# Kernel tuning notes

Hardware: AMD Instinct MI355X
Metric: run time of the kernel (lower is better)

The kernel has to match this reference:

```python
"""Hybrid bidirectional encoder trunk: DEPTH post-norm (DeepNorm) layers with parallel head groups.

Each layer:
  proj = h @ W_in  (one combined projection; columns split into q | k | v of the differential
                    attention group and u of the Fourier group)
  a = DiffAttn(q, k, v) with symmetric ALiBi, per-head RMSNorm, (1 - lambda_init) scale
  f = per-channel-group Re(DFT2 over (positions, group channels))(u) followed by a per-group linear map
  h = LayerNorm(alpha * h + concat(a, f) @ W_o)
  h = LayerNorm(alpha * h + SwiGLU(h))
Inputs: x (BATCH, SEQ, D_MODEL) float32 plus per-layer parameters stacked on a leading DEPTH axis.
Output: (BATCH, SEQ, D_MODEL).
"""
import math
import jax, jax.numpy as jnp
from jax import lax

D_MODEL = 1024
BATCH = 8
SEQ = 4096
DEPTH = 2

MIX_WIDTH = D_MODEL
ATT_WIDTH = MIX_WIDTH // 2
FOURIER_WIDTH = MIX_WIDTH - ATT_WIDTH
N_HEADS = 8
HEAD_DIM = ATT_WIDTH // (2 * N_HEADS)
V_HEAD_DIM = 2 * HEAD_DIM
N_FGROUPS = 4
FGROUP_DIM = FOURIER_WIDTH // N_FGROUPS
IN_COLS = 3 * ATT_WIDTH + FOURIER_WIDTH
D_FF = ((8 * D_MODEL + 3 * 256 - 1) // (3 * 256)) * 256
Q_BLOCK = 128
LN_EPS = 1e-5
SUBLN_EPS = 1e-5
ALPHA = (2.0 * DEPTH) ** 0.25
BETA = (8.0 * DEPTH) ** -0.25
LAMBDA_STD = 0.1


def layer_norm(x, g, b):
    x32 = x.astype(jnp.float32)
    mu = jnp.mean(x32, axis=-1, keepdims=True)
    var = jnp.mean(jnp.square(x32 - mu), axis=-1, keepdims=True)
    return ((x32 - mu) * lax.rsqrt(var + LN_EPS) * g + b).astype(x.dtype)


def lambda_init_fn(layer_idx):
    return 0.8 - 0.6 * math.exp(-0.3 * layer_idx)


def diff_attention(q, k, v, lam, lam_init, subln_g):
    B, S = q.shape[0], q.shape[1]
    nb = S // Q_BLOCK
    slopes = jnp.exp2(-8.0 * jnp.arange(1, N_HEADS + 1, dtype=jnp.float32) / N_HEADS)
    kpos = jnp.arange(S, dtype=jnp.float32)
    scale = HEAD_DIM ** -0.5
    qb = q.reshape(B, nb, Q_BLOCK, N_HEADS, 2, HEAD_DIM).transpose(1, 0, 2, 3, 4, 5)
    starts = jnp.arange(nb, dtype=jnp.float32) * Q_BLOCK

    def block(args):
        qi, start = args
        s = jnp.einsum('bqhcd,bkhcd->bhcqk', qi, k).astype(jnp.float32) * scale
        qpos = start + jnp.arange(Q_BLOCK, dtype=jnp.float32)
        dist = jnp.abs(qpos[:, None] - kpos[None, :])
        s = s - slopes[:, None, None, None] * dist[None, None]
        p = jax.nn.softmax(s, axis=-1)
        a = p[:, :, 0] - lam * p[:, :, 1]
        o = jnp.einsum('bhqk,bkhd->bqhd', a.astype(v.dtype), v).astype(jnp.float32)
        o = o * lax.rsqrt(jnp.mean(jnp.square(o), axis=-1, keepdims=True) + SUBLN_EPS)
        o = o * subln_g * (1.0 - lam_init)
        return o.astype(v.dtype)

    out = lax.map(block, (qb, starts))
    return out.transpose(1, 0, 2, 3, 4).reshape(B, S, N_HEADS * V_HEAD_DIM)


def fourier_mix(u, w_f, b_f):
    B, S = u.shape[0], u.shape[1]
    ug = u.reshape(B, S, N_FGROUPS, FGROUP_DIM).astype(jnp.float32)
    f = jnp.fft.fft(ug, axis=3, norm='ortho')
    f = jnp.fft.fft(f, axis=1, norm='ortho').real.astype(u.dtype)
    y = jnp.einsum('bsgc,gcd->bsgd', f, w_f)
    return y.reshape(B, S, FOURIER_WIDTH) + b_f


def swiglu(h, w_gu, w_down):
    gu = jnp.einsum('bsd,df->bsf', h, w_gu)
    g, up = gu[..., :D_FF], gu[..., D_FF:]
    return jnp.einsum('bsf,fd->bsd', jax.nn.silu(g) * up, w_down)


def setup_inputs(seed: int = 0) -> dict:
    key = jax.random.key(seed)
    ks = jax.random.split(key, 16)
    f32 = jnp.float32
    nrm = lambda k, shape: jax.random.normal(k, shape, f32)
    return {
        'x': nrm(ks[0], (BATCH, SEQ, D_MODEL)),
        'ln_in_g': 1.0 + 0.01 * nrm(ks[1], (D_MODEL,)),
        'ln_in_b': 0.01 * nrm(ks[2], (D_MODEL,)),
        'w_in': nrm(ks[3], (DEPTH, D_MODEL, IN_COLS)) * D_MODEL ** -0.5,
        'lam_params': LAMBDA_STD * nrm(ks[4], (DEPTH, 4, HEAD_DIM)),
        'subln_g': 1.0 + 0.01 * nrm(ks[5], (DEPTH, V_HEAD_DIM)),
        'w_f': nrm(ks[6], (DEPTH, N_FGROUPS, FGROUP_DIM, FGROUP_DIM)) * FGROUP_DIM ** -0.5,
        'b_f': 0.01 * nrm(ks[7], (DEPTH, FOURIER_WIDTH)),
        'w_o': nrm(ks[8], (DEPTH, MIX_WIDTH, D_MODEL)) * (MIX_WIDTH ** -0.5 * BETA),
        'ln1_g': 1.0 + 0.01 * nrm(ks[9], (DEPTH, D_MODEL)),
        'ln1_b': 0.01 * nrm(ks[10], (DEPTH, D_MODEL)),
        'w_gu': nrm(ks[11], (DEPTH, D_MODEL, 2 * D_FF)) * D_MODEL ** -0.5,
        'w_down': nrm(ks[12], (DEPTH, D_FF, D_MODEL)) * (D_FF ** -0.5 * BETA),
        'ln2_g': 1.0 + 0.01 * nrm(ks[13], (DEPTH, D_MODEL)),
        'ln2_b': 0.01 * nrm(ks[14], (DEPTH, D_MODEL)),
    }


def reference(x, ln_in_g, ln_in_b, w_in, lam_params, subln_g, w_f, b_f, w_o,
              ln1_g, ln1_b, w_gu, w_down, ln2_g, ln2_b):
    B, S = x.shape[0], x.shape[1]
    h = layer_norm(x, ln_in_g, ln_in_b)
    for l in range(DEPTH):
        lam_init = lambda_init_fn(l)
        proj = jnp.einsum('bsd,de->bse', h, w_in[l])
        q = proj[..., :ATT_WIDTH].reshape(B, S, N_HEADS, 2, HEAD_DIM)
        k = proj[..., ATT_WIDTH:2 * ATT_WIDTH].reshape(B, S, N_HEADS, 2, HEAD_DIM)
        v = proj[..., 2 * ATT_WIDTH:3 * ATT_WIDTH].reshape(B, S, N_HEADS, V_HEAD_DIM)
        u = proj[..., 3 * ATT_WIDTH:]
        lp = lam_params[l].astype(jnp.float32)
        lam = jnp.exp(jnp.sum(lp[0] * lp[1])) - jnp.exp(jnp.sum(lp[2] * lp[3])) + lam_init
        a = diff_attention(q, k, v, lam, lam_init, subln_g[l])
        f = fourier_mix(u, w_f[l], b_f[l])
        mix = jnp.einsum('bse,ed->bsd', jnp.concatenate([a, f], axis=-1), w_o[l])
        h = layer_norm(ALPHA * h + mix, ln1_g[l], ln1_b[l])
        h = layer_norm(ALPHA * h + swiglu(h, w_gu[l], w_down[l]), ln2_g[l], ln2_b[l])
    return h
```

## Files before the change

### kernel.hip

```cpp
#include <hip/hip_runtime.h>
#include <hip/hip_cooperative_groups.h>
#include <cstdio>
#include <cstdint>
namespace cg = cooperative_groups;
namespace pg8 {
#define PG8_LAS __attribute__((address_space(3)))
typedef unsigned short bf16_t;
typedef short bf16x8 __attribute__((ext_vector_type(8)));
typedef float f32x4 __attribute__((ext_vector_type(4)));
typedef unsigned u32x4 __attribute__((ext_vector_type(4)));
constexpr int BM = 256, BK = 64, HALF = 128, HTB = HALF * BK * 2  , STAGE_BYTES = 8 * HTB, NXCD = 8, WGM = 8;

__host__ __device__ __forceinline__ int lds_byte(int r, int c) { const int st = (r >> 4) * 2 + (c >> 5), rr = r & 15, cc = c & 31, ob = rr * 64 + cc * 2; return st * 1024 + (ob ^ (((ob >> 9) & 1) << 5)); }
__host__ __device__ __forceinline__ void stage_rc(int b, int& R, int& C) { const int st = b / 1024, sb = b % 1024, swz = sb ^ (((sb >> 9) & 1) << 5); R = (st >> 1) * 16 + swz / 64; C = (st & 1) * 32 + (swz % 64) / 2; }
__host__ __device__ __forceinline__ int perm32(int rho) { const int n = rho >> 4, i = rho & 15; return 8 * (i >> 2) + 4 * n + (i & 3); }

struct Unit { int pm, pn; };
struct Gemm { const bf16_t* A; const bf16_t* Bt; int M, N, K; };

struct StaticOrder {
    int nM, nN, nwg, G, c;
    __host__ __device__ void init(int M, int N, int G_, int c_) { nM = M / BM; nN = N / BM; nwg = nM * nN; G = G_; c = c_; }
    __host__ __device__ bool next(int i, Unit& u) const {
        const long L = (long)i * G + c; if (L >= nwg) return false;
// ... 80 lines not shown
                w.z = cvt_pk_bf16(sw(g1[0], u1[0]), sw(g1[1], u1[1])); w.w = cvt_pk_bf16(sw(g1[2], u1[2]), sw(g1[3], u1[3]));
                *(u32x4*)rowp = w; }
    }
};
struct EpiPre {
    static constexpr bool PERM = false, AFTER_DRAIN = false;
    const float* H; float* PRE; const float* bias; float alpha;
    __device__ __forceinline__ void operator()(const f32x4 (&acc)[2][2][4][2], const Unit& u, int wr, int wc, int fr, int fq) const {
        const int col0 = u.pn * BM + wc * 32 + 4 * fq;
#pragma unroll
        for (int ai = 0; ai < 2; ++ai)
#pragma unroll
            for (int m = 0; m < 4; ++m) { const size_t off = (size_t)(u.pm * BM + ai * HALF + wr * 64 + m * 16 + fr) * 1024 + col0;
#pragma unroll
                for (int bj = 0; bj < 2; ++bj)
#pragma unroll
                    for (int n = 0; n < 2; ++n) { const int cc = bj * HALF + n * 16;
                        const f32x4 hb = *(const f32x4*)(H + off + cc); f32x4 o = hb * alpha + acc[ai][bj][m][n];
                        if (bias) o += *(const f32x4*)(bias + col0 + cc);
                        *(f32x4*)(PRE + off + cc) = o; } }
    }
};
template <class Epi, class Sched, bool ALIGN_EPI = false, bool SP2 = false>
__device__ __forceinline__ void gemm_phase(PG8_LAS unsigned char* lds, const Gemm g, const Sched& S, const Epi& E) {
    int tid_ = threadIdx.x; asm volatile("" : "+v"(tid_));
    const int tid = tid_, wid = __builtin_amdgcn_readfirstlane(tid >> 6), lane = tid & 63, wr = wid >> 2, wc = wid & 3, fr = lane & 15, fq = lane >> 4;
    const int K = g.K, nt = K / BK;
    unsigned voffA[2], voffB[2];
#pragma unroll
    for (int i = 0; i < 2; ++i) { int R, C; stage_rc(tid * 16 + i * 8192, R, C); const int Rb = Epi::PERM ? ((R & ~31) + perm32(R & 31)) : R;
        voffA[i] = (unsigned)(R * K + C) * 2u; voffB[i] = (unsigned)(Rb * K + C) * 2u; }
    const size_t kstep = (size_t)(BK * 2);
    const size_t hstep = (size_t)HALF * K * 2;
    const size_t tstep = 2 * hstep;
    const unsigned ldsw = (unsigned)wid * 1024u;
    const int aoff = lds_byte(wr * 64 + fr, fq * 8), boff = lds_byte(wc * 32 + fr, fq * 8);
#define PG8_SA(b, h) (((b) * 2 + (h)) * HTB)
#define PG8_SB(b, h) ((4 + (b) * 2 + (h)) * HTB)
#define PG8_STAGE(bufoff, gbase, voff) do { _Pragma("unroll") for (int _i = 0; _i < 2; ++_i) \
        __builtin_amdgcn_global_load_lds((const unsigned*)((const char*)(gbase) + (voff)[_i]), (PG8_LAS unsigned*)(lds + (bufoff) + ldsw + _i * 8192), 16, 0, 0); } while (0)
#define PG8_LDA(dst, b, h) do { _Pragma("unroll") for (int m = 0; m < 4; ++m) _Pragma("unroll") for (int k = 0; k < 2; ++k) dst[m][k] = *(const PG8_LAS bf16x8*)(lds + PG8_SA(b, h) + aoff + m * 2048 + k * 1024); } while (0)
#define PG8_LDB(dst, b, h) do { _Pragma("unroll") for (int n = 0; n < 2; ++n) _Pragma("unroll") for (int k = 0; k < 2; ++k) dst[n][k] = *(const PG8_LAS bf16x8*)(lds + PG8_SB(b, h) + boff + n * 2048 + k * 1024); } while (0)
#define PG8_MMA(ai, bj, At, Bt) do { __builtin_amdgcn_s_setprio(1); _Pragma("unroll") for (int m = 0; m < 4; ++m) _Pragma("unroll") for (int n = 0; n < 2; ++n) _Pragma("unroll") for (int k = 0; k < 2; ++k) \
        acc[ai][bj][m][n] = __builtin_amdgcn_mfma_f32_16x16x32_bf16(Bt[n][k], At[m][k], acc[ai][bj][m][n], 0, 0, 0); __builtin_amdgcn_s_setprio(0); } while (0)
#define PG8_WAIT_V(n) asm volatile("s_waitcnt vmcnt(" #n ")" ::: "memory")
#define PG8_WAIT_L(n) asm volatile("s_waitcnt lgkmcnt(" #n ")" ::: "memory")
#define PG8_BAR __builtin_amdgcn_s_barrier()
#define PG8_SCHED __builtin_amdgcn_sched_barrier(0)
    Unit cur, nxt; int ui = 0;
// ... 204 lines not shown
    for (int r = 0; r < 16; ++r) { if (VAR == 3) { s[0][r] = s[0][r] * 0.5f; s[1][r] = s[1][r] * 0.5f; } else { s[0][r] = __builtin_amdgcn_exp2f(s[0][r]); s[1][r] = __builtin_amdgcn_exp2f(s[1][r]); } ra += s[0][r]; rb += s[1][r]; }
    lsum += ra + rb;
    }
    pf[0] = (u32x4){pg8::cvt_pk_bf16(s[0][0], s[0][1]), pg8::cvt_pk_bf16(s[0][2], s[0][3]), pg8::cvt_pk_bf16(s[0][4], s[0][5]), pg8::cvt_pk_bf16(s[0][6], s[0][7])};
    pf[1] = (u32x4){pg8::cvt_pk_bf16(s[0][8], s[0][9]), pg8::cvt_pk_bf16(s[0][10], s[0][11]), pg8::cvt_pk_bf16(s[0][12], s[0][13]), pg8::cvt_pk_bf16(s[0][14], s[0][15])};
    pf[2] = (u32x4){pg8::cvt_pk_bf16(s[1][0], s[1][1]), pg8::cvt_pk_bf16(s[1][2], s[1][3]), pg8::cvt_pk_bf16(s[1][4], s[1][5]), pg8::cvt_pk_bf16(s[1][6], s[1][7])};
    pf[3] = (u32x4){pg8::cvt_pk_bf16(s[1][8], s[1][9]), pg8::cvt_pk_bf16(s[1][10], s[1][11]), pg8::cvt_pk_bf16(s[1][12], s[1][13]), pg8::cvt_pk_bf16(s[1][14], s[1][15])};
}
#define ATT_VTR(dst, addr, off) asm volatile("ds_read_b64_tr_b16 %0, %1 offset:%2" : "=v"(dst) : "v"(addr), "i"(off))
__device__ __forceinline__ void attn_vload(s16x4 (&vlo)[8], s16x4 (&vhi)[8], unsigned va) {
    ATT_VTR(vlo[0], va, 0);    ATT_VTR(vhi[0], va, 512);  ATT_VTR(vlo[1], va, 1024); ATT_VTR(vhi[1], va, 1536);
    ATT_VTR(vlo[2], va, 2048); ATT_VTR(vhi[2], va, 2560); ATT_VTR(vlo[3], va, 3072); ATT_VTR(vhi[3], va, 3584);
    ATT_VTR(vlo[4], va, 4096); ATT_VTR(vhi[4], va, 4608); ATT_VTR(vlo[5], va, 5120); ATT_VTR(vhi[5], va, 5632);
    ATT_VTR(vlo[6], va, 6144); ATT_VTR(vhi[6], va, 6656); ATT_VTR(vlo[7], va, 7168); ATT_VTR(vhi[7], va, 7680);
}
__device__ __forceinline__ void attn_pv(f32x16 (&oc)[2], const u32x4 (&pf)[4], const s16x4 (&vlo)[8], const s16x4 (&vhi)[8]) {
#pragma unroll
    for (int d = 0; d < 2; ++d)
#pragma unroll
        for (int s4 = 0; s4 < 4; ++s4) { const s16x4 a = vlo[d * 4 + s4], b = vhi[d * 4 + s4]; const bf16x8 vf = (bf16x8){a[0], a[1], a[2], a[3], b[0], b[1], b[2], b[3]};
            oc[d] = __builtin_amdgcn_mfma_f32_32x32x16_bf16(vf, __builtin_bit_cast(bf16x8, pf[s4]), oc[d], 0, 0, 0); }
}
template <int VAR>
__device__ __forceinline__ void attn_unit(int b, int h, int qb, const bf16_t* QKV, bf16_t* AF, float lam, float oscale, const float* subg, const unsigned* kmax, LAS unsigned char* lds) {
    int tid_ = threadIdx.x; asm volatile("" : "+v"(tid_));
    const int tid = tid_, lane = tid & 63, r32 = lane & 31, hi = lane >> 5; const int wid = __builtin_amdgcn_readfirstlane(tid >> 6);
    const size_t rowbase = (size_t)b * SEQ; const int q0 = qb * 256 + wid * 32, tq = qb * 4;
    const float slope2 = __builtin_amdgcn_exp2f(-(float)(h + 1)) * 1.4426950408889634f;
    const int kkey = 8 * wid + (lane >> 3);
    const bf16_t* kg = QKV + (rowbase + kkey) * NQKV + 512 + h * 64 + (((lane & 7) ^ ((kkey >> 1) & 7)) << 3);
    const bf16_t* vg = QKV + (rowbase + 16 * (wid & 3) + 8 * (lane >> 5) + ((lane >> 2) & 7)) * NQKV + 1024 + h * 64 + 32 * (wid >> 2) + 8 * (lane & 3);
#define ATT_DMA_TILE(t, slot) do { __builtin_amdgcn_global_load_lds((const unsigned*)(kg + (size_t)(t) * 64 * NQKV), (LAS unsigned*)(lds + (slot) + wid * 1024), 16, 0, 0); \
                                   __builtin_amdgcn_global_load_lds((const unsigned*)(vg + (size_t)(t) * 64 * NQKV), (LAS unsigned*)(lds + (slot) + 8192 + wid * 1024), 16, 0, 0); } while (0)
    { const bf16_t* qg = kg - 512 + (size_t)(qb * 256) * NQKV;
#pragma unroll
      for (int p = 0; p < 4; ++p) __builtin_amdgcn_global_load_lds((const unsigned*)(qg + (size_t)p * 64 * NQKV), (LAS unsigned*)(lds + ATT_QOFF + p * 8192 + wid * 1024), 16, 0, 0); }
    ATT_DMA_TILE(tq, 0);
    const int kofA = r32 * 128 + ((hi ^ ((r32 >> 1) & 7)) << 4), kofB = kofA ^ 64;
    const LAS unsigned char* ql = lds + ATT_QOFF + wid * 4096;
    const int vrb = 8192 + ((lane >> 4) & 1) * 32 + (lane & 3) * 8 + (4 * hi + ((lane & 15) >> 2)) * 64;
    f32x16 o[2][2], cb0, sA[2], sB[2]; float mref = 0.f, lrow[2] = {0.f, 0.f};
#pragma unroll
    for (int d = 0; d < 2; ++d)
#pragma unroll
        for (int r = 0; r < 16; ++r) { o[0][d][r] = 0.f; o[1][d][r] = 0.f; }
    const float kb0 = (float)(4 * hi) - (float)(q0 + r32);
    const float step = -64.0f * slope2;
    asm volatile("s_waitcnt vmcnt(0)" ::: "memory");
    __syncthreads();
    int nL, nR;
    {
        const int qrow = tid >> 1, qc = tid & 1; float qs = 0.f;
#pragma unroll
        for (int ch = 0; ch < 4; ++ch) { const bf16x8 v = *(const LAS bf16x8*)(lds + ATT_QOFF + qrow * 128 + (((4 * qc + ch) ^ ((qrow >> 1) & 7)) << 4));
#pragma unroll
            for (int e = 0; e < 8; ++e) { const float f = __uint_as_float(((unsigned)(unsigned short)v[e]) << 16); qs += f * f; } }
#pragma unroll
        for (int of = 1; of < 64; of <<= 1) qs = __builtin_fmaxf(qs, __shfl_xor(qs, of));
        LAS float* red = (LAS float*)(lds + ATT_QOFF + 32768);
// ... 51 lines not shown
    }
    float inv[2];
#pragma unroll
    for (int c = 0; c < 2; ++c) { const float lt = lrow[c] + __shfl_xor(lrow[c], 32); inv[c] = 1.0f / lt; }
    const float w1 = lam * inv[1];
    float ss = 0.f;
#pragma unroll
    for (int d = 0; d < 2; ++d)
#pragma unroll
        for (int r = 0; r < 16; ++r) { const float v = o[0][d][r] * inv[0] - o[1][d][r] * w1; o[0][d][r] = v; ss += v * v; }
    ss += __shfl_xor(ss, 32);
    const float sc = oscale / sqrtf(ss * (1.0f / 64.0f) + SUBLN_EPS);
    bf16_t* orow = AF + (rowbase + q0 + r32) * 1024 + h * 64;
#pragma unroll
    for (int d = 0; d < 2; ++d)
#pragma unroll
        for (int g4 = 0; g4 < 4; ++g4) { const int dc = 32 * d + 8 * g4 + 4 * hi; const f32x4 gg = *(const f32x4*)(subg + dc);
            u32x2 w; w.x = pg8::cvt_pk_bf16(o[0][d][4 * g4] * sc * gg[0], o[0][d][4 * g4 + 1] * sc * gg[1]); w.y = pg8::cvt_pk_bf16(o[0][d][4 * g4 + 2] * sc * gg[2], o[0][d][4 * g4 + 3] * sc * gg[3]);
            *(u32x2*)(orow + dc) = w; }
    __syncthreads();
#undef ATT_DMA_TILE
}

#define RLX_AGENT __ATOMIC_RELAXED, __HIP_MEMORY_SCOPE_AGENT
constexpr int CW_KMAX = 1024;
constexpr int CW_BAR = 4096;
#define XB_TMO      128
#define XB_XCNT(j)  (256  + 64 * (j))
#define XB_XSUB(j)  (1280 + 64 * (j))
#define XB_XGEN(j)  (2304 + 64 * (j))
#define XB_TOP      3328
#define XB_TOPGEN   3392
#define XCD_BAR_WORDS 3456
#define XB_SPIN_CAP (1u << 18)

__device__ __forceinline__ unsigned xb_ld(unsigned* p)              { return __hip_atomic_load(p, __ATOMIC_RELAXED, __HIP_MEMORY_SCOPE_AGENT); }
__device__ __forceinline__ unsigned xb_add(unsigned* p, unsigned v) { return __hip_atomic_fetch_add(p, v, __ATOMIC_RELAXED, __HIP_MEMORY_SCOPE_AGENT); }
__device__ __forceinline__ unsigned xb_xcc_id() { return (unsigned)__builtin_amdgcn_s_getreg((3 << 11) | 20) & 0xFu; }
#define XB_SPIN(cond, bar) do { unsigned _sp = 0; while (cond) { __builtin_amdgcn_s_sleep(1); \
    if ((++_sp & 255u) == 0u) { if (xb_ld(&(bar)[XB_TMO])) break; if (_sp > XB_SPIN_CAP) { atomicAdd(&(bar)[XB_TMO], 1u); break; } } } } while (0)

struct XcdBarrier {
    unsigned* bar; unsigned x;
    volatile LAS unsigned* st;
};

__device__ __forceinline__ XcdBarrier xcd_barrier_post(unsigned* bar, volatile LAS unsigned* st) {
    XcdBarrier b; b.bar = bar; b.x = xb_xcc_id(); b.st = st;
    if (threadIdx.x == 0) (void)xb_add(&bar[XB_XCNT(b.x)], 1u);
    return b;
}
__device__ __forceinline__ void xcd_barrier_complete(unsigned* bar, unsigned x, unsigned& nloc, unsigned& nx) {
    const unsigned G = gridDim.x * gridDim.y * gridDim.z;
    unsigned sum, cnt, mine, sp = 0u;
    for (;;) {
        sum = 0u; cnt = 0u; mine = 0u;
#pragma unroll
        for (unsigned j = 0; j < 16; ++j) { const unsigned c = xb_ld(&bar[XB_XCNT(j)]); sum += c; cnt += (c > 0u) ? 1u : 0u; mine = (j == x) ? c : mine; }
        if (sum == G) break;
        __builtin_amdgcn_s_sleep(1);
        if ((++sp & 255u) == 0u) { if (xb_ld(&bar[XB_TMO])) break; if (sp > XB_SPIN_CAP) { atomicAdd(&bar[XB_TMO], 1u); break; } }
    }
    nloc = mine > 0u ? mine : 1u; nx = cnt > 0u ? cnt : 1u;
}

__device__ __forceinline__ void xcd_barrier(const XcdBarrier& b) {
    asm volatile("s_waitcnt vmcnt(0)" ::: "memory");
    __syncthreads();
    if (threadIdx.x == 0) {
        unsigned* bar = b.bar;
        __builtin_amdgcn_s_waitcnt(0);
        unsigned nloc = b.st[0], nx = b.st[1];
        if (nloc == 0u) { xcd_barrier_complete(bar, b.x, nloc, nx); b.st[0] = nloc; b.st[1] = nx; }
        const unsigned old = xb_add(&bar[XB_XSUB(b.x)], 1u);
        const unsigned gen = old / nloc;
        if (old + 1u == (gen + 1u) * nloc) {
            __builtin_amdgcn_fence(__ATOMIC_RELEASE, "agent");
            asm volatile("s_waitcnt vmcnt(0)" ::: "memory");
            const unsigned og = xb_add(&bar[XB_TOP], 1u);
            const unsigned tg = og / nx;
            if (og + 1u == (tg + 1u) * nx) xb_add(&bar[XB_TOPGEN], 1u);
            else XB_SPIN(xb_ld(&bar[XB_TOPGEN]) == tg, bar);
            __builtin_amdgcn_fence(__ATOMIC_ACQUIRE, "agent");
            xb_add(&bar[XB_XGEN(b.x)], 1u);
            asm volatile("s_waitcnt vmcnt(0)" ::: "memory");
        } else {
            XB_SPIN(xb_ld(&bar[XB_XGEN(b.x)]) == gen, bar);
            __builtin_amdgcn_fence(__ATOMIC_ACQUIRE, "agent");
            asm volatile("s_waitcnt vmcnt(0)" ::: "memory");
        }
    }
    __syncthreads();
}


#ifndef PH_MASK
#define PH_MASK 0xFFFF
#endif
#define PH(k) if constexpr ((PH_MASK >> (k)) & 1)
#ifndef REP_MASK
#define REP_MASK 0
#endif
#define REP(k) for (int rep_ = 0; rep_ < ((((REP_MASK) >> (k)) & 1) ? 2 : 1); ++rep_)
#define GRID_SYNC_CG() do { __threadfence(); grid.sync(); } while (0)
#define GRID_SYNC() xcd_barrier(bar)
__global__ void __launch_bounds__(NTHREADS, 2) fwd_megakernel(Args args) {
    extern __shared__ __attribute__((aligned(16))) unsigned char lds_raw[];
    cg::grid_group grid = cg::this_grid();
    LAS unsigned char* lds = (LAS unsigned char*)lds_raw;
    const int G = gridDim.x, bx = blockIdx.x;
    const int vcu = (G % 8 == 0) ? (bx % 8) * (G / 8) + bx / 8 : bx;
    const int NGW = G * NWAVES;
#define LANE_VARS int tid_ = threadIdx.x; asm volatile("" : "+v"(tid_)); const int tid = tid_, lane = tid & 63, wave = __builtin_amdgcn_readfirstlane(tid >> 6), gw = vcu * NWAVES + wave; (void)tid; (void)lane; (void)gw;
    unsigned char* ws = args.ws;
    volatile LAS unsigned* MISC = (volatile LAS unsigned*)(lds + 131072);
    if (threadIdx.x < 64) MISC[threadIdx.x] = 0u;
    __syncthreads();
    XcdBarrier bar = xcd_barrier_post((unsigned*)(ws + WS_CTL) + CW_BAR, MISC + 8);
    const float* x = args.in[0]; const float* ln_in_g = args.in[1]; const float* ln_in_b = args.in[2]; const float* w_in = args.in[3];
    const float* lam_params = args.in[4]; const float* subln_g = args.in[5]; const float* w_f = args.in[6]; const float* b_f = args.in[7];
    const float* w_o = args.in[8]; const float* ln1_g = args.in[9]; const float* ln1_b = args.in[10]; const float* w_gu = args.in[11];
    const float* w_down = args.in[12]; const float* ln2_g = args.in[13]; const float* ln2_b = args.in[14];
    bf16_t* XN = (bf16_t*)(ws + WS_XN); bf16_t* AF = XN; float* H = (float*)(ws + WS_H); float* PRE = args.out;
    bf16_t* QKV = (bf16_t*)(ws + WS_QKV); bf16_t* XT = (bf16_t*)(ws + WS_XT); bf16_t* ACT = (bf16_t*)(ws + WS_ACT); bf16_t* DMAT = (bf16_t*)(ws + WS_DMAT);

    PH(0) REP(0) {
        LANE_VARS
        LAS float* scr = (LAS float*)(lds + wave * 8704);
        LAS float* tabc = (LAS float*)(lds + 8 * 8704); LAS float* tabs = tabc + 128;
        if (tid < 128) { const float a = (float)tid * (1.0f / 128.0f); tabc[tid] = __builtin_amdgcn_cosf(a) * 0.08838834764831845f; tabs[tid] = __builtin_amdgcn_sinf(a) * 0.08838834764831845f; }
        __syncthreads();
        constexpr int I_QKV = 16 * 48, I_O = 8 * 32, I_GU = 16 * 176, I_D = 44 * 32, I_L = I_QKV + I_O + I_GU + I_D;
        for (int it = gw; it < DEPTH * I_L; it += NGW) {
            const int l = it / I_L; int r = it % I_L; unsigned char* wl = ws + WS_W + (size_t)l * W_LAYER;
            if (r < I_QKV) { const int kb = r / 48, nb = r % 48; tr_item(w_in + (size_t)l * DM * 2048, 2048, (bf16_t*)(wl + W_QKV), DM, 64 * kb, 32 * nb, 0, nb < 16 ? QSCALE : 1.0f, scr, lane); continue; } r -= I_QKV;
            if (r < I_O) { const int kb = r / 32, nb = r % 32; tr_item(w_o + (size_t)l * DM * DM, DM, (bf16_t*)(wl + W_O), DM, 64 * kb, 32 * nb, 0, 1.0f, scr, lane); continue; } r -= I_O;
            if (r < I_GU) { const int kb = r / 176, nb = r % 176; tr_item(w_gu + (size_t)l * DM * NGU, NGU, (bf16_t*)(wl + W_GU), DM, 64 * kb, 32 * nb, 1, 1.0f, scr, lane); continue; } r -= I_GU;
            { const int kb = r / 32, nb = r % 32; tr_item(w_down + (size_t)l * FF * DM, DM, (bf16_t*)(wl + W_D), FF, 64 * kb, 32 * nb, 0, 1.0f, scr, lane); }
        }
        for (int it = gw; it < DEPTH * 1024; it += NGW) {
            const int l = it >> 10, r = it & 1023, g = r >> 8, kb = (r >> 4) & 15, cb = r & 15;
            const float* src = w_in + (size_t)l * DM * 2048 + (size_t)(64 * kb + lane) * 2048 + 1536 + 128 * g;
            float ac[8], as[8];
#pragma unroll
            for (int j = 0; j < 8; ++j) { ac[j] = 0.f; as[j] = 0.f; }
            for (int c4 = 0; c4 < 32; ++c4) { const f32x4 w = *(const f32x4*)(src + 4 * c4);
#pragma unroll
// ... 3 lines not shown
            bf16_t* dst = (bf16_t*)(ws + WS_W + (size_t)l * W_LAYER + W_U);
#pragma unroll
            for (int j = 0; j < 8; ++j) { const int ch = 128 * g + 8 * cb + j;
                dst[(size_t)(2 * ch) * DM + 64 * kb + lane] = (bf16_t)f2bf(ac[j]); dst[(size_t)(2 * ch + 1) * DM + 64 * kb + lane] = (bf16_t)f2bf(as[j]); }
        }
        for (int it = gw; it < DEPTH * 1024; it += NGW) {
            const int l = it >> 10, r = it & 1023, g = r >> 8, nb = (r >> 4) & 15, cb = r & 15;
            const float* wo = w_o + (size_t)l * DM * DM + (size_t)(512 + 128 * g) * DM + 64 * nb + lane;
            const float* wf = w_f + (size_t)l * 4 * 128 * 128 + (size_t)g * 128 * 128 + (size_t)(8 * cb) * 128;
            float a8[8];
#pragma unroll
            for (int j = 0; j < 8; ++j) a8[j] = 0.f;
            for (int d = 0; d < 128; ++d) { const float w = wo[(size_t)d * DM];
#pragma unroll
                for (int j = 0; j < 8; ++j) a8[j] += wf[j * 128 + d] * w; }
            u32x4 o; o.x = pk2(a8[0], a8[1]); o.y = pk2(a8[2], a8[3]); o.z = pk2(a8[4], a8[5]); o.w = pk2(a8[6], a8[7]);
            *(u32x4*)((bf16_t*)(ws + WS_W + (size_t)l * W_LAYER + W_O) + (size_t)(64 * nb + lane) * DM + 512 + 128 * g + 8 * cb) = o;
        }
        for (int it = gw; it < DEPTH * 16; it += NGW) {
            const int l = it >> 4, nb = it & 15; const float* wo = w_o + (size_t)l * DM * DM + (size_t)512 * DM + 64 * nb + lane; const float* bf = b_f + l * 512;
            float a = 0.f; for (int j = 0; j < 512; ++j) a += bf[j] * wo[(size_t)j * DM];
            ((float*)(ws + WS_W + (size_t)l * W_LAYER + W_BO))[64 * nb + lane] = a;
        }
        for (int it = gw * 64 + lane; it < 4096 * 1024; it += NGW * 64) {
            const int s = it >> 10, c8 = (it & 1023) * 8, part = c8 >> 12, sp0 = c8 & 4095; float v[8];
#pragma unroll
            for (int j = 0; j < 8; ++j) { const float a = (float)((s * (sp0 + j)) & 4095) * (1.0f / 4096.0f); v[j] = (part ? -__builtin_amdgcn_sinf(a) : __builtin_amdgcn_cosf(a)) * 0.015625f; }
            u32x4 o; o.x = pk2(v[0], v[1]); o.y = pk2(v[2], v[3]); o.z = pk2(v[4], v[5]); o.w = pk2(v[6], v[7]);
            *(u32x4*)(DMAT + (size_t)s * 8192 + c8) = o;
        }
        for (int m = gw; m < MTOK; m += NGW) ln_row(x + (size_t)m * DM, ln_in_g, ln_in_b, H + (size_t)m * DM, XN + (size_t)m * DM, lane);
    }

#ifdef BENCH_KIND
    {
        float a[16];
#pragma unroll
        for (int k = 0; k < 16; ++k) a[k] = 0.001f * (float)(threadIdx.x + k);
#pragma unroll 1
        for (int it = 0; it < 8192; ++it) {
#pragma unroll
            for (int k = 0; k < 16; ++k) {
#if BENCH_KIND == 1
                asm volatile("v_fma_f32 %0, %0, %1, %2" : "+v"(a[k]) : "v"(0.999f), "v"(0.0005f));
#else
                asm volatile("v_exp_f32 %0, %0" : "+v"(a[k]));
#endif
            }
        }
        float t = 0.f;
#pragma unroll
        for (int k = 0; k < 16; ++k) t += a[k];
        if (t == 12345.678f) ((float*)(ws + WS_CTL))[8192 + threadIdx.x] = t;
    }
#endif
    GRID_SYNC_CG();

#pragma unroll 1
    for (int l = 0; l < DEPTH; ++l) {
        unsigned char* wl = ws + WS_W + (size_t)l * W_LAYER;
        const bf16_t* Wqkv_t = (const bf16_t*)(wl + W_QKV); const bf16_t* Wu_t = (const bf16_t*)(wl + W_U); const bf16_t* Wo_t = (const bf16_t*)(wl + W_O);
        const bf16_t* Wgu_t = (const bf16_t*)(wl + W_GU); const bf16_t* Wd_t = (const bf16_t*)(wl + W_D); const float* bias_o = (const float*)(wl + W_BO);
        PH(1) REP(1) { pg8::Gemm g{XN, Wqkv_t, MTOK, NQKV, DM}; pg8::StaticOrder S; S.init(MTOK, NQKV, G, bx);
          pg8::EpiQKV E{QKV, (unsigned*)(ws + WS_CTL) + CW_KMAX + l * 64};
          pg8::gemm_phase<pg8::EpiQKV, pg8::StaticOrder, true, true>(lds, g, S, E); }
        PH(2) REP(2) { pg8::Gemm g{Wu_t, XN, NU2, MTOK, DM}; pg8::StaticOrder S; S.init(NU2, MTOK, G, bx);
          pg8::EpiBf16 E{XT, SEQ, SEQ, (size_t)NU2 * SEQ};
          pg8::gemm_phase<pg8::EpiBf16, pg8::StaticOrder, true, true>(lds, g, S, E); }
        GRID_SYNC();
        PH(3) REP(3) {
            const float* lp = lam_params + l * 128; float d01 = 0.f, d23 = 0.f;
            for (int i = 0; i < 32; ++i) { d01 += lp[i] * lp[32 + i]; d23 += lp[64 + i] * lp[96 + i]; }
            const float lam_init = 0.8f - 0.6f * expf(-0.3f * (float)l);
            const float lam = expf(d01) - expf(d23) + lam_init;
            const unsigned* kmaxl = (const unsigned*)(ws + WS_CTL) + CW_KMAX + l * 64;
            if (G == 256) {
                for (int i = 0; i < 4; ++i) { const int hs = (vcu >> 4) & 1; const int hh = hs ? (i == 0 ? 1 : i == 1 ? 6 : i == 2 ? 2 : 5) : (i == 0 ? 0 : i == 1 ? 7 : i == 2 ? 3 : 4);
                    const int qq = (i & 1) ? 15 - (vcu & 15) : (vcu & 15);
                    attn_unit<0>(vcu >> 5, hh, qq, QKV, AF, lam, 1.0f - lam_init, subln_g + l * 64, kmaxl, lds); }
            } else {
                for (int u = vcu; u < BATCH * NHEAD * 16; u += G) attn_unit<0>(u >> 7, (u >> 4) & 7, u & 15, QKV, AF, lam, 1.0f - lam_init, subln_g + l * 64, kmaxl, lds);
            }
        }
        PH(4) REP(4) { pg8::Gemm g{DMAT, XT, SEQ, BATCH * 512, 2 * SEQ}; pg8::StaticOrder S; S.init(SEQ, BATCH * 512, G, bx);
          pg8::EpiDft E{AF};
          pg8::gemm_phase<pg8::EpiDft, pg8::StaticOrder, true, true>(lds, g, S, E); }
        GRID_SYNC();
        PH(5) REP(5) { pg8::Gemm g{AF, Wo_t, MTOK, DM, DM}; pg8::StaticOrder S; S.init(MTOK, DM, G, bx);
          pg8::EpiPre E{H, PRE, bias_o, ALPHA};
          pg8::gemm_phase<pg8::EpiPre, pg8::StaticOrder, true, true>(lds, g, S, E); }
        GRID_SYNC();
        PH(6) REP(6) { LANE_VARS for (int m = gw; m < MTOK; m += NGW) ln_row(PRE + (size_t)m * DM, ln1_g + l * DM, ln1_b + l * DM, H + (size_t)m * DM, XN + (size_t)m * DM, lane); }
        GRID_SYNC();
        PH(7) REP(7) { pg8::Gemm g{XN, Wgu_t, MTOK, NGU, DM}; pg8::StaticOrder S; S.init(MTOK, NGU, G, bx);
          pg8::EpiSwiGLU E{ACT, FF};
          pg8::gemm_phase<pg8::EpiSwiGLU, pg8::StaticOrder, true, true>(lds, g, S, E); }
        GRID_SYNC();
        PH(8) REP(8) { pg8::Gemm g{ACT, Wd_t, MTOK, DM, FF}; pg8::StaticOrder S; S.init(MTOK, DM, G, bx);
          pg8::EpiPre E{H, PRE, nullptr, ALPHA};
          pg8::gemm_phase<pg8::EpiPre, pg8::StaticOrder, true, true>(lds, g, S, E); }
        GRID_SYNC();
        PH(9) { LANE_VARS const bool last = (l == DEPTH - 1);
          for (int m = gw; m < MTOK; m += NGW) ln_row(PRE + (size_t)m * DM, ln2_g + l * DM, ln2_b + l * DM, last ? PRE + (size_t)m * DM : H + (size_t)m * DM, XN + (size_t)m * DM, lane); }
        if (l + 1 < DEPTH) GRID_SYNC();
    }
}

constexpr int LDS_BYTES = 147456;
extern "C" void kernel_launch(void* const* d_in, const int* in_sizes, int n_in, void* d_out, int out_size, void* d_ws, size_t ws_size, hipStream_t stream) {
    static int grid = 0;
    if (grid == 0) {
        if (n_in != 15 || out_size != MTOK * DM || ws_size < WS_END) { fprintf(stderr, "kernel_launch: unexpected problem (n_in %d, out %d, ws %zu)\n", n_in, out_size, ws_size); grid = -1; return; }
        int dev = 0, cus = 0, per_cu = 0;
        hipGetDevice(&dev); hipDeviceGetAttribute(&cus, hipDeviceAttributeMultiprocessorCount, dev);
        hipFuncSetAttribute((const void*)fwd_megakernel, hipFuncAttributeMaxDynamicSharedMemorySize, LDS_BYTES);
        hipOccupancyMaxActiveBlocksPerMultiprocessor(&per_cu, (const void*)fwd_megakernel, NTHREADS, LDS_BYTES);
        if (per_cu < 1) { fprintf(stderr, "kernel_launch: occupancy query says %d blocks per CU\n", per_cu); grid = -1; return; }
        grid = cus;
        (void)hipGetLastError();
    }
    if (grid < 0) return;
    if (hipMemsetAsync((char*)d_ws + WS_CTL, 0, 65536, stream) != hipSuccess) { fprintf(stderr, "kernel_launch: memset failed\n"); return; }
    Args a{};
    for (int i = 0; i < 15; ++i) a.in[i] = (const float*)d_in[i];
    a.out = (float*)d_out; a.ws = (unsigned char*)d_ws;
    void* kargs[] = {&a};
    hipError_t e = hipLaunchCooperativeKernel((const void*)fwd_megakernel, dim3(grid), dim3(NTHREADS), kargs, LDS_BYTES, stream);
    if (e != hipSuccess) fprintf(stderr, "cooperative launch failed: %s (grid %d)\n", hipGetErrorString(e), grid);
}
```

Baseline: 3.416 ms.

## Replace dense DFT GEMM with factored 64x64 MFMA FFT and trim register usage

Result: faster. 2.931 ms (-14.2%).

```diff
diff --git a/kernel.hip b/kernel.hip
--- a/kernel.hip
+++ b/kernel.hip
@@ -126,9 +126,9 @@
     }
 };
 template <class Epi, class Sched, bool ALIGN_EPI = false, bool SP2 = false>
-__device__ __forceinline__ void gemm_phase(PG8_LAS unsigned char* lds, const Gemm g, const Sched& S, const Epi& E) {
-    int tid_ = threadIdx.x; asm volatile("" : "+v"(tid_));
-    const int tid = tid_, wid = __builtin_amdgcn_readfirstlane(tid >> 6), lane = tid & 63, wr = wid >> 2, wc = wid & 3, fr = lane & 15, fq = lane >> 4;
+__device__ __forceinline__ void gemm_phase(PG8_LAS unsigned char* lds, const Gemm g, const Sched& S, const Epi& E, const int wave_id) {
+    int lane_ = __builtin_amdgcn_mbcnt_hi(~0u, __builtin_amdgcn_mbcnt_lo(~0u, 0u)); asm volatile("" : "+v"(lane_));
+    const int wid = wave_id, lane = lane_, tid = wid * 64 + lane, wr = wid >> 2, wc = wid & 3, fr = lane & 15, fq = lane >> 4;
     const int K = g.K, nt = K / BK;
     unsigned voffA[2], voffB[2];
 #pragma unroll
@@ -379,19 +379,21 @@
             oc[d] = __builtin_amdgcn_mfma_f32_32x32x16_bf16(vf, __builtin_bit_cast(bf16x8, pf[s4]), oc[d], 0, 0, 0); }
 }
 template <int VAR>
-__device__ __forceinline__ void attn_unit(int b, int h, int qb, const bf16_t* QKV, bf16_t* AF, float lam, float oscale, const float* subg, const unsigned* kmax, LAS unsigned char* lds) {
-    int tid_ = threadIdx.x; asm volatile("" : "+v"(tid_));
-    const int tid = tid_, lane = tid & 63, r32 = lane & 31, hi = lane >> 5; const int wid = __builtin_amdgcn_readfirstlane(tid >> 6);
+__device__ __forceinline__ void attn_unit(int b, int h, int qb, const bf16_t* QKV, bf16_t* AF, float lam, float oscale, const float* subg, const unsigned* kmax, LAS unsigned char* lds, const int wave_id) {
+    int lane_ = __builtin_amdgcn_mbcnt_hi(~0u, __builtin_amdgcn_mbcnt_lo(~0u, 0u)); asm volatile("" : "+v"(lane_));
+    const int wid = wave_id, lane = lane_, tid = wid * 64 + lane, r32 = lane & 31, hi = lane >> 5;
     const size_t rowbase = (size_t)b * SEQ; const int q0 = qb * 256 + wid * 32, tq = qb * 4;
-    const float slope2 = __builtin_amdgcn_exp2f(-(float)(h + 1)) * 1.4426950408889634f;
+    const float slope2 = __uint_as_float(__builtin_amdgcn_readfirstlane(__float_as_uint(__builtin_amdgcn_exp2f(-(float)(h + 1)) * 1.4426950408889634f)));
     const int kkey = 8 * wid + (lane >> 3);
-    const bf16_t* kg = QKV + (rowbase + kkey) * NQKV + 512 + h * 64 + (((lane & 7) ^ ((kkey >> 1) & 7)) << 3);
-    const bf16_t* vg = QKV + (rowbase + 16 * (wid & 3) + 8 * (lane >> 5) + ((lane >> 2) & 7)) * NQKV + 1024 + h * 64 + 32 * (wid >> 2) + 8 * (lane & 3);
-#define ATT_DMA_TILE(t, slot) do { __builtin_amdgcn_global_load_lds((const unsigned*)(kg + (size_t)(t) * 64 * NQKV), (LAS unsigned*)(lds + (slot) + wid * 1024), 16, 0, 0); \
-                                   __builtin_amdgcn_global_load_lds((const unsigned*)(vg + (size_t)(t) * 64 * NQKV), (LAS unsigned*)(lds + (slot) + 8192 + wid * 1024), 16, 0, 0); } while (0)
-    { const bf16_t* qg = kg - 512 + (size_t)(qb * 256) * NQKV;
-#pragma unroll
-      for (int p = 0; p < 4; ++p) __builtin_amdgcn_global_load_lds((const unsigned*)(qg + (size_t)p * 64 * NQKV), (LAS unsigned*)(lds + ATT_QOFF + p * 8192 + wid * 1024), 16, 0, 0); }
+    const unsigned kvo = (unsigned)(kkey * NQKV + 512 + h * 64 + (((lane & 7) ^ ((kkey >> 1) & 7)) << 3)) * 2u;
+    const unsigned vvo = (unsigned)((16 * (wid & 3) + 8 * (lane >> 5) + ((lane >> 2) & 7)) * NQKV + 1024 + h * 64 + 32 * (wid >> 2) + 8 * (lane & 3)) * 2u;
+    const char* qkvb = (const char*)(QKV + rowbase * NQKV);
+#define ATT_DMA_TILE(t, slot) do { const char* tb_ = qkvb + (size_t)(t) * (64 * NQKV * 2); \
+        __builtin_amdgcn_global_load_lds((const unsigned*)(tb_ + kvo), (LAS unsigned*)(lds + (slot) + wid * 1024), 16, 0, 0); \
+        __builtin_amdgcn_global_load_lds((const unsigned*)(tb_ + vvo), (LAS unsigned*)(lds + (slot) + 8192 + wid * 1024), 16, 0, 0); } while (0)
+    { const char* qb_ = qkvb + (size_t)(qb * 256) * (NQKV * 2) - 1024;
+#pragma unroll
+      for (int p = 0; p < 4; ++p) __builtin_amdgcn_global_load_lds((const unsigned*)(qb_ + (size_t)p * (64 * NQKV * 2) + kvo), (LAS unsigned*)(lds + ATT_QOFF + p * 8192 + wid * 1024), 16, 0, 0); }
     ATT_DMA_TILE(tq, 0);
     const int kofA = r32 * 128 + ((hi ^ ((r32 >> 1) & 7)) << 4), kofB = kofA ^ 64;
     const LAS unsigned char* ql = lds + ATT_QOFF + wid * 4096;
@@ -489,6 +491,112 @@
 #undef ATT_DMA_TILE
 }
 
+constexpr int FFT_TAB = 65536;
+__device__ __forceinline__ void fft_tables(LAS unsigned char* lds, const int wave_id) {
+    int lane_ = __builtin_amdgcn_mbcnt_hi(~0u, __builtin_amdgcn_mbcnt_lo(~0u, 0u)); asm volatile("" : "+v"(lane_));
+    const int tid = wave_id * 64 + lane_;
+    for (int e = tid; e < 4096; e += NTHREADS) { const int row = e >> 6, col = e & 63; const float a = (float)((row * col) & 63) * (1.0f / 64.0f);
+        const int off = row * 128 + ((((col >> 3) ^ ((row >> 1) & 7)) << 4) | ((col & 7) << 1));
+        *(LAS bf16_t*)(lds + FFT_TAB + off) = (bf16_t)f2bf(__builtin_amdgcn_cosf(a)); *(LAS bf16_t*)(lds + FFT_TAB + 8192 + off) = (bf16_t)f2bf(__builtin_amdgcn_sinf(a)); }
+}
+__device__ __forceinline__ bf16x8 fft_tr8(unsigned addr) {
+    s16x4 lo, hi;
+    asm volatile("ds_read_b64_tr_b16 %0, %1" : "=v"(lo) : "v"(addr));
+    asm volatile("ds_read_b64_tr_b16 %0, %1 offset:256" : "=v"(hi) : "v"(addr));
+    asm volatile("s_waitcnt lgkmcnt(0)" ::: "memory");
+    return (bf16x8){lo[0], lo[1], lo[2], lo[3], hi[0], hi[1], hi[2], hi[3]};
+}
+__device__ __forceinline__ void fft_item(int b, int co, const bf16_t* XT, bf16_t* AF, LAS unsigned char* lds, const int wave_id) {
+    int lane_ = __builtin_amdgcn_mbcnt_hi(~0u, __builtin_amdgcn_mbcnt_lo(~0u, 0u)); asm volatile("" : "+v"(lane_));
+    const int wid = wave_id, lane = lane_, tid = wid * 64 + lane, r32 = lane & 31, hi = lane >> 5;
+    const bf16_t* src = XT + ((size_t)(b * 512 + co * 8 + wid) * 2) * SEQ;
+    LAS unsigned char* wl = lds + wid * 8192;
+    f32x16 yr[2][2], ym[2][2];
+#pragma unroll
+    for (int rb = 0; rb < 2; ++rb)
+#pragma unroll
+        for (int cb = 0; cb < 2; ++cb)
+#pragma unroll
+            for (int r = 0; r < 16; ++r) { yr[rb][cb][r] = 0.f; ym[rb][cb][r] = 0.f; }
+    const int tsw = (r32 >> 1) & 7;
+#pragma unroll
+    for (int rb = 0; rb < 2; ++rb) {
+#pragma unroll
+        for (int part = 0; part < 2; ++part)
+#pragma unroll
+            for (int i = 0; i < 4; ++i)
+                __builtin_amdgcn_global_load_lds((const unsigned*)(src + part * SEQ + 64 * (16 * i + (lane >> 2)) + 32 * rb + 8 * (lane & 3)), (LAS unsigned*)(wl + part * 4096 + i * 1024), 16, 0, 0);
+        asm volatile("s_waitcnt vmcnt(0)" ::: "memory");
+        const unsigned abase = (unsigned)(wid * 8192) + (8 * hi + ((lane & 15) >> 2)) * 64 + ((lane >> 4) & 1) * 32 + (lane & 3) * 8;
+#pragma unroll
+        for (int ks = 0; ks < 4; ++ks) {
+            const bf16x8 ac = fft_tr8(abase + ks * 1024), as = fft_tr8(abase + 4096 + ks * 1024);
+            const u32x4 asu = __builtin_bit_cast(u32x4, as); const bf16x8 an = __builtin_bit_cast(bf16x8, (u32x4){asu.x ^ 0x80008000u, asu.y ^ 0x80008000u, asu.z ^ 0x80008000u, asu.w ^ 0x80008000u});
+#pragma unroll
+            for (int cb = 0; cb < 2; ++cb) {
+                const int toff = (32 * cb + r32) * 128 + (((2 * ks + hi) ^ tsw) << 4);
+                const bf16x8 tc = *(const LAS bf16x8*)(lds + FFT_TAB + toff), ts = *(const LAS bf16x8*)(lds + FFT_TAB + 8192 + toff);
+                yr[rb][cb] = __builtin_amdgcn_mfma_f32_32x32x16_bf16(ac, tc, yr[rb][cb], 0, 0, 0);
+                yr[rb][cb] = __builtin_amdgcn_mfma_f32_32x32x16_bf16(an, ts, yr[rb][cb], 0, 0, 0);
+                ym[rb][cb] = __builtin_amdgcn_mfma_f32_32x32x16_bf16(ac, ts, ym[rb][cb], 0, 0, 0);
+                ym[rb][cb] = __builtin_amdgcn_mfma_f32_32x32x16_bf16(as, tc, ym[rb][cb], 0, 0, 0);
+            }
+        }
+    }
+    u32x4 pr[2][2][2], pm[2][2][2];
+#pragma unroll
+    for (int rb = 0; rb < 2; ++rb)
+#pragma unroll
+        for (int cb = 0; cb < 2; ++cb) {
+            const int cp = 32 * cb + r32; float vr[16], vm[16];
+#pragma unroll
+            for (int r = 0; r < 16; ++r) { const int bp = 32 * rb + (r & 3) + 8 * (r >> 2) + 4 * hi; const float a = (float)((bp * cp) & 4095) * (1.0f / 4096.0f);
+                const float cs = __builtin_amdgcn_cosf(a) * 0.015625f, sn = __builtin_amdgcn_sinf(a) * 0.015625f;
+                vr[r] = yr[rb][cb][r] * cs - ym[rb][cb][r] * sn; vm[r] = -(yr[rb][cb][r] * sn + ym[rb][cb][r] * cs); }
+#pragma unroll
+            for (int s2 = 0; s2 < 2; ++s2) {
+                pr[rb][cb][s2] = (u32x4){pg8::cvt_pk_bf16(vr[8 * s2], vr[8 * s2 + 1]), pg8::cvt_pk_bf16(vr[8 * s2 + 2], vr[8 * s2 + 3]), pg8::cvt_pk_bf16(vr[8 * s2 + 4], vr[8 * s2 + 5]), pg8::cvt_pk_bf16(vr[8 * s2 + 6], vr[8 * s2 + 7])};
+                pm[rb][cb][s2] = (u32x4){pg8::cvt_pk_bf16(vm[8 * s2], vm[8 * s2 + 1]), pg8::cvt_pk_bf16(vm[8 * s2 + 2], vm[8 * s2 + 3]), pg8::cvt_pk_bf16(vm[8 * s2 + 4], vm[8 * s2 + 5]), pg8::cvt_pk_bf16(vm[8 * s2 + 6], vm[8 * s2 + 7])}; }
+        }
+    f32x16 out[2][2];
+#pragma unroll
+    for (int db = 0; db < 2; ++db)
+#pragma unroll
+        for (int cb = 0; cb < 2; ++cb)
+#pragma unroll
+            for (int r = 0; r < 16; ++r) out[db][cb][r] = 0.f;
+#pragma unroll
+    for (int db = 0; db < 2; ++db)
+#pragma unroll
+        for (int rb = 0; rb < 2; ++rb)
+#pragma unroll
+            for (int s2 = 0; s2 < 2; ++s2) {
+                const int rowo = (32 * db + r32) * 128 + 8 * hi;
+                typedef unsigned u32x2v __attribute__((ext_vector_type(2)));
+                const u32x2v c0 = *(const LAS u32x2v*)(lds + FFT_TAB + rowo + (((4 * rb + 2 * s2) ^ tsw) << 4)), c1 = *(const LAS u32x2v*)(lds + FFT_TAB + rowo + (((4 * rb + 2 * s2 + 1) ^ tsw) << 4));
+                const u32x2v s0 = *(const LAS u32x2v*)(lds + FFT_TAB + 8192 + rowo + (((4 * rb + 2 * s2) ^ tsw) << 4)), s1 = *(const LAS u32x2v*)(lds + FFT_TAB + 8192 + rowo + (((4 * rb + 2 * s2 + 1) ^ tsw) << 4));
+                const bf16x8 fc = __builtin_bit_cast(bf16x8, (u32x4){c0.x, c0.y, c1.x, c1.y}), fs = __builtin_bit_cast(bf16x8, (u32x4){s0.x, s0.y, s1.x, s1.y});
+#pragma unroll
+                for (int cb = 0; cb < 2; ++cb) {
+                    out[db][cb] = __builtin_amdgcn_mfma_f32_32x32x16_bf16(fc, __builtin_bit_cast(bf16x8, pr[rb][cb][s2]), out[db][cb], 0, 0, 0);
+                    out[db][cb] = __builtin_amdgcn_mfma_f32_32x32x16_bf16(fs, __builtin_bit_cast(bf16x8, pm[rb][cb][s2]), out[db][cb], 0, 0, 0);
+                }
+            }
+    __syncthreads();
+#pragma unroll
+    for (int db = 0; db < 2; ++db)
+#pragma unroll
+        for (int cb = 0; cb < 2; ++cb)
+#pragma unroll
+            for (int r = 0; r < 16; ++r) { const int so = 32 * cb + r32 + 64 * (32 * db + (r & 3) + 8 * (r >> 2) + 4 * hi);
+                *(LAS bf16_t*)(lds + so * 16 + wid * 2) = (bf16_t)f2bf(out[db][cb][r]); }
+    __syncthreads();
+#pragma unroll
+    for (int i = 0; i < 8; ++i) { const int so = i * 512 + tid; const u32x4 v = *(const LAS u32x4*)(lds + so * 16);
+        *(u32x4*)(AF + ((size_t)b * SEQ + so) * 1024 + 512 + co * 8) = v; }
+    __syncthreads();
+}
+
 #define RLX_AGENT __ATOMIC_RELAXED, __HIP_MEMORY_SCOPE_AGENT
 constexpr int CW_KMAX = 1024;
 constexpr int CW_BAR = 4096;
@@ -512,9 +620,9 @@
     volatile LAS unsigned* st;
 };
 
-__device__ __forceinline__ XcdBarrier xcd_barrier_post(unsigned* bar, volatile LAS unsigned* st) {
+__device__ __forceinline__ XcdBarrier xcd_barrier_post(unsigned* bar, volatile LAS unsigned* st, bool t0) {
     XcdBarrier b; b.bar = bar; b.x = xb_xcc_id(); b.st = st;
-    if (threadIdx.x == 0) (void)xb_add(&bar[XB_XCNT(b.x)], 1u);
+    if (t0) (void)xb_add(&bar[XB_XCNT(b.x)], 1u);
     return b;
 }
 __device__ __forceinline__ void xcd_barrier_complete(unsigned* bar, unsigned x, unsigned& nloc, unsigned& nx) {
@@ -531,10 +639,10 @@
     nloc = mine > 0u ? mine : 1u; nx = cnt > 0u ? cnt : 1u;
 }
 
-__device__ __forceinline__ void xcd_barrier(const XcdBarrier& b) {
+__device__ __forceinline__ void xcd_barrier(const XcdBarrier& b, bool t0) {
     asm volatile("s_waitcnt vmcnt(0)" ::: "memory");
     __syncthreads();
-    if (threadIdx.x == 0) {
+    if (t0) {
         unsigned* bar = b.bar;
         __builtin_amdgcn_s_waitcnt(0);
         unsigned nloc = b.st[0], nx = b.st[1];
@@ -561,6 +669,12 @@
 }
 
 
+__device__ __forceinline__ int lane_id_fresh() { int l = __builtin_amdgcn_mbcnt_hi(~0u, __builtin_amdgcn_mbcnt_lo(~0u, 0u)); asm volatile("" : "+v"(l)); return l; }
+__device__ __forceinline__ void* karg_ptr(int idx) {
+    const __attribute__((address_space(4))) char* p = (const __attribute__((address_space(4))) char*)__builtin_amdgcn_kernarg_segment_ptr();
+    asm volatile("" : "+s"(p));
+    return *(void* const __attribute__((address_space(4)))*)(p + 8 * idx);
+}
 #ifndef PH_MASK
 #define PH_MASK 0xFFFF
 #endif
@@ -570,26 +684,47 @@
 #endif
 #define REP(k) for (int rep_ = 0; rep_ < ((((REP_MASK) >> (k)) & 1) ? 2 : 1); ++rep_)
 #define GRID_SYNC_CG() do { __threadfence(); grid.sync(); } while (0)
-#define GRID_SYNC() xcd_barrier(bar)
+#define THREAD0() (wave_s == 0 && lane_id_fresh() == 0)
+#define GRID_SYNC() do { XcdBarrier bar_; bar_.bar = (unsigned*)(ws + WS_CTL) + CW_BAR; bar_.x = xb_xcc_id(); bar_.st = (volatile LAS unsigned*)(lds + 131072) + 8; xcd_barrier(bar_, THREAD0()); } while (0)
 __global__ void __launch_bounds__(NTHREADS, 2) fwd_megakernel(Args args) {
     extern __shared__ __attribute__((aligned(16))) unsigned char lds_raw[];
     cg::grid_group grid = cg::this_grid();
     LAS unsigned char* lds = (LAS unsigned char*)lds_raw;
-    const int G = gridDim.x, bx = blockIdx.x;
-    const int vcu = (G % 8 == 0) ? (bx % 8) * (G / 8) + bx / 8 : bx;
+    const int wave_s = __builtin_amdgcn_readfirstlane(threadIdx.x >> 6);
+    constexpr int G = 256;
+    const int bx = blockIdx.x & 255;
+    const int vcu = (bx % 8) * (G / 8) + bx / 8;
     const int NGW = G * NWAVES;
-#define LANE_VARS int tid_ = threadIdx.x; asm volatile("" : "+v"(tid_)); const int tid = tid_, lane = tid & 63, wave = __builtin_amdgcn_readfirstlane(tid >> 6), gw = vcu * NWAVES + wave; (void)tid; (void)lane; (void)gw;
-    unsigned char* ws = args.ws;
+#define LANE_VARS int lane_ = __builtin_amdgcn_mbcnt_hi(~0u, __builtin_amdgcn_mbcnt_lo(~0u, 0u)); asm volatile("" : "+v"(lane_)); const int lane = lane_, wave = wave_s, tid = wave * 64 + lane, gw = vcu * NWAVES + wave; (void)tid; (void)lane; (void)gw;
+#define KARG(i) (karg_ptr(i))
+#define ws ((unsigned char*)KARG(16))
+#define x_in ((const float*)KARG(0))
+#define ln_in_g ((const float*)KARG(1))
+#define ln_in_b ((const float*)KARG(2))
+#define w_in ((const float*)KARG(3))
+#define lam_params ((const float*)KARG(4))
+#define subln_g ((const float*)KARG(5))
+#define w_f ((const float*)KARG(6))
+#define b_f ((const float*)KARG(7))
+#define w_o ((const float*)KARG(8))
+#define ln1_g ((const float*)KARG(9))
+#define ln1_b ((const float*)KARG(10))
+#define w_gu ((const float*)KARG(11))
+#define w_down ((const float*)KARG(12))
+#define ln2_g ((const float*)KARG(13))
+#define ln2_b ((const float*)KARG(14))
+#define PRE ((float*)KARG(15))
+#define XN ((bf16_t*)(ws + WS_XN))
+#define AF XN
+#define H ((float*)(ws + WS_H))
+#define QKV ((bf16_t*)(ws + WS_QKV))
+#define XT ((bf16_t*)(ws + WS_XT))
+#define ACT ((bf16_t*)(ws + WS_ACT))
+    (void)args;
     volatile LAS unsigned* MISC = (volatile LAS unsigned*)(lds + 131072);
-    if (threadIdx.x < 64) MISC[threadIdx.x] = 0u;
+    if (wave_s == 0) MISC[lane_id_fresh()] = 0u;
     __syncthreads();
-    XcdBarrier bar = xcd_barrier_post((unsigned*)(ws + WS_CTL) + CW_BAR, MISC + 8);
-    const float* x = args.in[0]; const float* ln_in_g = args.in[1]; const float* ln_in_b = args.in[2]; const float* w_in = args.in[3];
-    const float* lam_params = args.in[4]; const float* subln_g = args.in[5]; const float* w_f = args.in[6]; const float* b_f = args.in[7];
-    const float* w_o = args.in[8]; const float* ln1_g = args.in[9]; const float* ln1_b = args.in[10]; const float* w_gu = args.in[11];
-    const float* w_down = args.in[12]; const float* ln2_g = args.in[13]; const float* ln2_b = args.in[14];
-    bf16_t* XN = (bf16_t*)(ws + WS_XN); bf16_t* AF = XN; float* H = (float*)(ws + WS_H); float* PRE = args.out;
-    bf16_t* QKV = (bf16_t*)(ws + WS_QKV); bf16_t* XT = (bf16_t*)(ws + WS_XT); bf16_t* ACT = (bf16_t*)(ws + WS_ACT); bf16_t* DMAT = (bf16_t*)(ws + WS_DMAT);
+    (void)xcd_barrier_post((unsigned*)(ws + WS_CTL) + CW_BAR, MISC + 8, THREAD0());
 
     PH(0) REP(0) {
         LANE_VARS
@@ -639,14 +774,7 @@
             float a = 0.f; for (int j = 0; j < 512; ++j) a += bf[j] * wo[(size_t)j * DM];
             ((float*)(ws + WS_W + (size_t)l * W_LAYER + W_BO))[64 * nb + lane] = a;
         }
-        for (int it = gw * 64 + lane; it < 4096 * 1024; it += NGW * 64) {
-            const int s = it >> 10, c8 = (it & 1023) * 8, part = c8 >> 12, sp0 = c8 & 4095; float v[8];
-#pragma unroll
-            for (int j = 0; j < 8; ++j) { const float a = (float)((s * (sp0 + j)) & 4095) * (1.0f / 4096.0f); v[j] = (part ? -__builtin_amdgcn_sinf(a) : __builtin_amdgcn_cosf(a)) * 0.015625f; }
-            u32x4 o; o.x = pk2(v[0], v[1]); o.y = pk2(v[2], v[3]); o.z = pk2(v[4], v[5]); o.w = pk2(v[6], v[7]);
-            *(u32x4*)(DMAT + (size_t)s * 8192 + c8) = o;
-        }
-        for (int m = gw; m < MTOK; m += NGW) ln_row(x + (size_t)m * DM, ln_in_g, ln_in_b, H + (size_t)m * DM, XN + (size_t)m * DM, lane);
+        for (int m = gw; m < MTOK; m += NGW) ln_row(x_in + (size_t)m * DM, ln_in_g, ln_in_b, H + (size_t)m * DM, XN + (size_t)m * DM, lane);
     }
 
 #ifdef BENCH_KIND
@@ -680,10 +808,10 @@
         const bf16_t* Wgu_t = (const bf16_t*)(wl + W_GU); const bf16_t* Wd_t = (const bf16_t*)(wl + W_D); const float* bias_o = (const float*)(wl + W_BO);
         PH(1) REP(1) { pg8::Gemm g{XN, Wqkv_t, MTOK, NQKV, DM}; pg8::StaticOrder S; S.init(MTOK, NQKV, G, bx);
           pg8::EpiQKV E{QKV, (unsigned*)(ws + WS_CTL) + CW_KMAX + l * 64};
-          pg8::gemm_phase<pg8::EpiQKV, pg8::StaticOrder, true, true>(lds, g, S, E); }
+          pg8::gemm_phase<pg8::EpiQKV, pg8::StaticOrder, true, true>(lds, g, S, E, wave_s); }
         PH(2) REP(2) { pg8::Gemm g{Wu_t, XN, NU2, MTOK, DM}; pg8::StaticOrder S; S.init(NU2, MTOK, G, bx);
           pg8::EpiBf16 E{XT, SEQ, SEQ, (size_t)NU2 * SEQ};
-          pg8::gemm_phase<pg8::EpiBf16, pg8::StaticOrder, true, true>(lds, g, S, E); }
+          pg8::gemm_phase<pg8::EpiBf16, pg8::StaticOrder, true, true>(lds, g, S, E, wave_s); }
         GRID_SYNC();
         PH(3) REP(3) {
             const float* lp = lam_params + l * 128; float d01 = 0.f, d23 = 0.f;
@@ -694,28 +822,27 @@
             if (G == 256) {
                 for (int i = 0; i < 4; ++i) { const int hs = (vcu >> 4) & 1; const int hh = hs ? (i == 0 ? 1 : i == 1 ? 6 : i == 2 ? 2 : 5) : (i == 0 ? 0 : i == 1 ? 7 : i == 2 ? 3 : 4);
                     const int qq = (i & 1) ? 15 - (vcu & 15) : (vcu & 15);
-                    attn_unit<0>(vcu >> 5, hh, qq, QKV, AF, lam, 1.0f - lam_init, subln_g + l * 64, kmaxl, lds); }
+                    attn_unit<0>(vcu >> 5, hh, qq, QKV, AF, lam, 1.0f - lam_init, subln_g + l * 64, kmaxl, lds, wave_s); }
             } else {
-                for (int u = vcu; u < BATCH * NHEAD * 16; u += G) attn_unit<0>(u >> 7, (u >> 4) & 7, u & 15, QKV, AF, lam, 1.0f - lam_init, subln_g + l * 64, kmaxl, lds);
+                for (int u = vcu; u < BATCH * NHEAD * 16; u += G) attn_unit<0>(u >> 7, (u >> 4) & 7, u & 15, QKV, AF, lam, 1.0f - lam_init, subln_g + l * 64, kmaxl, lds, wave_s);
             }
         }
-        PH(4) REP(4) { pg8::Gemm g{DMAT, XT, SEQ, BATCH * 512, 2 * SEQ}; pg8::StaticOrder S; S.init(SEQ, BATCH * 512, G, bx);
-          pg8::EpiDft E{AF};
-          pg8::gemm_phase<pg8::EpiDft, pg8::StaticOrder, true, true>(lds, g, S, E); }
+        PH(4) REP(4) { fft_tables(lds, wave_s); __syncthreads();
+          for (int it = vcu; it < BATCH * 64; it += G) fft_item(it >> 6, it & 63, XT, AF, lds, wave_s); }
         GRID_SYNC();
         PH(5) REP(5) { pg8::Gemm g{AF, Wo_t, MTOK, DM, DM}; pg8::StaticOrder S; S.init(MTOK, DM, G, bx);
           pg8::EpiPre E{H, PRE, bias_o, ALPHA};
-          pg8::gemm_phase<pg8::EpiPre, pg8::StaticOrder, true, true>(lds, g, S, E); }
+          pg8::gemm_phase<pg8::EpiPre, pg8::StaticOrder, true, true>(lds, g, S, E, wave_s); }
         GRID_SYNC();
         PH(6) REP(6) { LANE_VARS for (int m = gw; m < MTOK; m += NGW) ln_row(PRE + (size_t)m * DM, ln1_g + l * DM, ln1_b + l * DM, H + (size_t)m * DM, XN + (size_t)m * DM, lane); }
         GRID_SYNC();
         PH(7) REP(7) { pg8::Gemm g{XN, Wgu_t, MTOK, NGU, DM}; pg8::StaticOrder S; S.init(MTOK, NGU, G, bx);
           pg8::EpiSwiGLU E{ACT, FF};
-          pg8::gemm_phase<pg8::EpiSwiGLU, pg8::StaticOrder, true, true>(lds, g, S, E); }
+          pg8::gemm_phase<pg8::EpiSwiGLU, pg8::StaticOrder, true, true>(lds, g, S, E, wave_s); }
         GRID_SYNC();
         PH(8) REP(8) { pg8::Gemm g{ACT, Wd_t, MTOK, DM, FF}; pg8::StaticOrder S; S.init(MTOK, DM, G, bx);
           pg8::EpiPre E{H, PRE, nullptr, ALPHA};
-          pg8::gemm_phase<pg8::EpiPre, pg8::StaticOrder, true, true>(lds, g, S, E); }
+          pg8::gemm_phase<pg8::EpiPre, pg8::StaticOrder, true, true>(lds, g, S, E, wave_s); }
         GRID_SYNC();
         PH(9) { LANE_VARS const bool last = (l == DEPTH - 1);
           for (int m = gw; m < MTOK; m += NGW) ln_row(PRE + (size_t)m * DM, ln2_g + l * DM, ln2_b + l * DM, last ? PRE + (size_t)m * DM : H + (size_t)m * DM, XN + (size_t)m * DM, lane); }
@@ -723,6 +850,15 @@
     }
 }
 
+#undef ws
+#undef x_in
+#undef PRE
+#undef XN
+#undef AF
+#undef H
+#undef QKV
+#undef XT
+#undef ACT
 constexpr int LDS_BYTES = 147456;
 extern "C" void kernel_launch(void* const* d_in, const int* in_sizes, int n_in, void* d_out, int out_size, void* d_ws, size_t ws_size, hipStream_t stream) {
     static int grid = 0;
@@ -733,6 +869,7 @@
         hipFuncSetAttribute((const void*)fwd_megakernel, hipFuncAttributeMaxDynamicSharedMemorySize, LDS_BYTES);
         hipOccupancyMaxActiveBlocksPerMultiprocessor(&per_cu, (const void*)fwd_megakernel, NTHREADS, LDS_BYTES);
         if (per_cu < 1) { fprintf(stderr, "kernel_launch: occupancy query says %d blocks per CU\n", per_cu); grid = -1; return; }
+        if (cus != 256) { fprintf(stderr, "kernel_launch: built for a 256-CU device, found %d CUs\n", cus); grid = -1; return; }
         grid = cus;
         (void)hipGetLastError();
     }
```
